# Kernel optimization log

Hardware: AMD Instinct MI355X
Metric: run time of the kernel (lower is better)

Reference implementation:

```python
"""Hybrid decoder layer (1 layer): parallel head groups (Hymba-style) of a chunked causal
gMLP spatial-gating mixer and an mLSTM matrix-memory mixer, sharing one RMSNorm, one
combined input projection and one output projection, followed by a PEER product-key
expert-retrieval channel mixer and a final RMSNorm.

Inputs:  x (BATCH, SEQ, D_MODEL) float32 plus learned parameters (see setup_inputs).
Output:  (BATCH, SEQ, D_MODEL).
"""
import jax, jax.numpy as jnp
from jax import lax
import numpy as np

D_MODEL = 2048
BATCH = 4
SEQ = 8192
DEPTH = 1

EPS = 1e-6
GM_HEADS = 8
GM_HEAD_DIM = 128
GM_W = GM_HEADS * GM_HEAD_DIM
GM_CHUNK = 128
ML_HEADS = 4
ML_QK_DIM = 128
ML_V_DIM = 256
ML_QK_W = ML_HEADS * ML_QK_DIM
ML_W = ML_HEADS * ML_V_DIM
ML_CHUNK = 128
ML_CONV = 4
MIX_W = GM_W + ML_W
SPLITS = [GM_W, GM_W, ML_QK_W, ML_QK_W, ML_W, ML_W, ML_HEADS, ML_HEADS]
PROJ_W = sum(SPLITS)
PEER_HEADS = 8
PEER_QDIM = 128
PEER_HALF = PEER_QDIM // 2
N_KEYS = 128
N_EXPERTS = N_KEYS * N_KEYS
PEER_TOPK = 16
PEER_TOKENS = 128


def rmsnorm(x, g):
    xf = x.astype(jnp.float32)
    y = xf * lax.rsqrt(jnp.mean(xf * xf, axis=-1, keepdims=True) + EPS)
    return (y * g.astype(jnp.float32)).astype(x.dtype)


def head_rmsnorm(y, g, n_heads):
    shp = y.shape
    yh = y.reshape(shp[:-1] + (n_heads, shp[-1] // n_heads))
    return rmsnorm(yh, g.reshape(n_heads, -1)).reshape(shp)


def causal_depthwise_conv(x, w, b):
    c = x.shape[-1]
    y = lax.conv_general_dilated(x, w[:, None, :].astype(x.dtype), window_strides=(1,),
                                 padding=[(w.shape[0] - 1, 0)],
                                 dimension_numbers=("NWC", "WIO", "NWC"),
                                 feature_group_count=c)
    return y + b.astype(x.dtype)


def mlstm_chunk_step(carry, inp):
    """One chunk of the stabilised chunkwise-parallel mLSTM.
    carry: C (B,H,dk,dv), n (B,H,dk), m (B,H) -- stabilised states (true = exp(m)*state)
    inp: q,k (B,H,L,dk), v (B,H,L,dv), ig, lf (B,H,L) log input / log forget gates."""
    C, n, m = carry
    q, k, v, ig, lf = inp
    L = q.shape[2]
    causal = jnp.tril(jnp.ones((L, L), dtype=bool))
    b = jnp.cumsum(lf, axis=-1)
    dmat = b[..., :, None] - b[..., None, :] + ig[..., None, :]
    dmat = jnp.where(causal, dmat, -jnp.inf)
    inter = b + m[..., None]
    m_t = jnp.maximum(inter, jnp.max(dmat, axis=-1))
    w_intra = jnp.exp(dmat - m_t[..., None])
    a_inter = jnp.exp(inter - m_t)
    s = jnp.einsum("bhtd,bhsd->bhts", q, k) * w_intra
    num = jnp.einsum("bhts,bhsv->bhtv", s, v) + a_inter[..., None] * jnp.einsum("bhtd,bhdv->bhtv", q, C)
    den = jnp.sum(s, axis=-1) + a_inter * jnp.einsum("bhtd,bhd->bht", q, n)
    h = num / jnp.maximum(jnp.abs(den), jnp.exp(-m_t))[..., None]
    b_end = b[..., -1]
    g = b_end[..., None] - b + ig
    m_new = jnp.maximum(b_end + m, jnp.max(g, axis=-1))
    ws = jnp.exp(g - m_new[..., None])
    ac = jnp.exp(b_end + m - m_new)
    C_new = ac[..., None, None] * C + jnp.einsum("bhs,bhsd,bhsv->bhdv", ws, k, v)
    n_new = ac[..., None] * n + jnp.einsum("bhs,bhsd->bhd", ws, k)
    return (C_new, n_new, m_new), h


def setup_inputs(seed: int = 0) -> dict:
    key = jax.random.key(seed)
    ks = jax.random.split(key, 24)
    f32 = jnp.float32
    nrm = lambda k, shp, s: jax.random.normal(k, shp, f32) * s
    gain = lambda k, n: 1.0 + 0.02 * jax.random.normal(k, (n,), f32)
    tri = jnp.tril(jnp.ones((GM_CHUNK, GM_CHUNK), f32))
    return {
        "x": jax.random.normal(ks[0], (BATCH, SEQ, D_MODEL), f32),
        "norm1_g": gain(ks[1], D_MODEL),
        "w_in": nrm(ks[2], (D_MODEL, PROJ_W), D_MODEL ** -0.5),
        "gm_vnorm_g": gain(ks[3], GM_W),
        "w_spatial": nrm(ks[4], (GM_HEADS, GM_CHUNK, GM_CHUNK), 0.5 * GM_CHUNK ** -0.5) * tri,
        "b_spatial": 1.0 + 0.01 * jax.random.normal(ks[5], (GM_HEADS, GM_CHUNK), f32),
        "ml_conv_w": nrm(ks[6], (ML_CONV, 2 * ML_QK_W), ML_CONV ** -0.5),
        "ml_conv_b": nrm(ks[7], (2 * ML_QK_W,), 0.01),
        "ml_b_i": nrm(ks[8], (ML_HEADS,), 0.1),
        "ml_b_f": jnp.linspace(3.0, 6.0, ML_HEADS, dtype=f32) + nrm(ks[9], (ML_HEADS,), 0.1),
        "gm_out_g": gain(ks[10], GM_W),
        "ml_out_g": gain(ks[11], ML_W),
        "w_out": nrm(ks[12], (MIX_W, D_MODEL), MIX_W ** -0.5),
        "norm2_g": gain(ks[13], D_MODEL),
        "peer_wq": nrm(ks[14], (D_MODEL, PEER_HEADS * PEER_QDIM), D_MODEL ** -0.5),
        "peer_k1": nrm(ks[15], (PEER_HEADS, N_KEYS, PEER_HALF), PEER_HALF ** -0.5),
        "peer_k2": nrm(ks[16], (PEER_HEADS, N_KEYS, PEER_HALF), PEER_HALF ** -0.5),
        "peer_u": nrm(ks[17], (N_EXPERTS, D_MODEL), D_MODEL ** -0.5),
        "peer_v": nrm(ks[18], (N_EXPERTS, D_MODEL), (PEER_HEADS * PEER_TOPK) ** -0.5),
        "final_g": gain(ks[19], D_MODEL),
    }


def reference(x, norm1_g, w_in, gm_vnorm_g, w_spatial, b_spatial, ml_conv_w, ml_conv_b,
              ml_b_i, ml_b_f, gm_out_g, ml_out_g, w_out, norm2_g, peer_wq, peer_k1,
              peer_k2, peer_u, peer_v, final_g):
    B, S, D = x.shape
    f32 = jnp.float32
    for _layer in range(DEPTH):
        h = rmsnorm(x, norm1_g)
        proj = h @ w_in.astype(h.dtype)
        idx = np.cumsum(SPLITS)[:-1].tolist()
        p_u, p_v, p_q, p_k, p_mv, p_o, p_i, p_f = jnp.split(proj, idx, axis=-1)

        nc_g = S // GM_CHUNK
        u = jax.nn.gelu(p_u)
        vg = rmsnorm(jax.nn.gelu(p_v), gm_vnorm_g)
        vc = vg.reshape(B, nc_g, GM_CHUNK, GM_HEADS, GM_HEAD_DIM)
        causal = jnp.tril(jnp.ones((GM_CHUNK, GM_CHUNK), dtype=bool))
        ws_m = jnp.where(causal, w_spatial, 0.0).astype(vc.dtype)
        mixed = jnp.einsum("hts,bcshd->bcthd", ws_m, vc) + b_spatial.T.astype(vc.dtype)[None, None, :, :, None]
        y_gm = u * mixed.reshape(B, S, GM_W)

        qk = jax.nn.silu(causal_depthwise_conv(jnp.concatenate([p_q, p_k], axis=-1), ml_conv_w, ml_conv_b))
        q, k = jnp.split(qk.astype(f32), 2, axis=-1)
        q = q.reshape(B, S, ML_HEADS, ML_QK_DIM)
        k = k.reshape(B, S, ML_HEADS, ML_QK_DIM) * (ML_QK_DIM ** -0.5)
        v = p_mv.astype(f32).reshape(B, S, ML_HEADS, ML_V_DIM)
        ig = p_i.astype(f32) + ml_b_i.astype(f32)
        lf = jax.nn.log_sigmoid(p_f.astype(f32) + ml_b_f.astype(f32))
        nc_m = S // ML_CHUNK
        to_c = lambda a: jnp.transpose(a.reshape(B, nc_m, ML_CHUNK, ML_HEADS, a.shape[-1]), (1, 0, 3, 2, 4))
        to_cg = lambda a: jnp.transpose(a.reshape(B, nc_m, ML_CHUNK, ML_HEADS), (1, 0, 3, 2))
        init = (jnp.zeros((B, ML_HEADS, ML_QK_DIM, ML_V_DIM), f32),
                jnp.zeros((B, ML_HEADS, ML_QK_DIM), f32),
                jnp.zeros((B, ML_HEADS), f32))
        _, hs = lax.scan(mlstm_chunk_step, init, (to_c(q), to_c(k), to_c(v), to_cg(ig), to_cg(lf)))
        h_ml = jnp.transpose(hs, (1, 0, 3, 2, 4)).reshape(B, S, ML_W).astype(x.dtype)
        y_ml = jax.nn.sigmoid(p_o) * h_ml

        y_mix = jnp.concatenate([head_rmsnorm(y_gm, gm_out_g, GM_HEADS),
                                 head_rmsnorm(y_ml, ml_out_g, ML_HEADS)], axis=-1)
        x = x + y_mix @ w_out.astype(y_mix.dtype)

        h2 = rmsnorm(x, norm2_g)
        T = B * S
        hb = h2.reshape(T // PEER_TOKENS, PEER_TOKENS, D)

        def peer_block(xc):
            qp = (xc @ peer_wq.astype(xc.dtype)).reshape(PEER_TOKENS, PEER_HEADS, PEER_QDIM)
            q1, q2 = qp[..., :PEER_HALF], qp[..., PEER_HALF:]
            s1 = jnp.einsum("thd,hnd->thn", q1, peer_k1.astype(xc.dtype)).astype(f32)
            s2 = jnp.einsum("thd,hnd->thn", q2, peer_k2.astype(xc.dtype)).astype(f32)
            v1, i1 = lax.top_k(s1, PEER_TOPK)
            v2, i2 = lax.top_k(s2, PEER_TOPK)
            cand_s = (v1[..., :, None] + v2[..., None, :]).reshape(PEER_TOKENS, PEER_HEADS, PEER_TOPK * PEER_TOPK)
            cand_i = (i1[..., :, None] * N_KEYS + i2[..., None, :]).reshape(PEER_TOKENS, PEER_HEADS, PEER_TOPK * PEER_TOPK)
            sv, pos = lax.top_k(cand_s, PEER_TOPK)
            eidx = jnp.take_along_axis(cand_i, pos, axis=-1)
            gate = jax.nn.softmax(sv, axis=-1).astype(xc.dtype)
            u_sel = peer_u.astype(xc.dtype)[eidx]
            v_sel = peer_v.astype(xc.dtype)[eidx]
            act = jax.nn.gelu(jnp.einsum("td,thkd->thk", xc, u_sel))
            return jnp.einsum("thk,thkd->td", gate * act, v_sel)

        y_peer = lax.map(peer_block, hb).reshape(B, S, D)
        x = x + y_peer
    return rmsnorm(x, final_g)
```

## Files before the change

### kernel.hip

```cpp
#include <hip/hip_runtime.h>
#include <hip/hip_cooperative_groups.h>
#include <cstdio>
#include <cstdint>
namespace cg = cooperative_groups;
namespace pg8 {
#define PG8_LAS __attribute__((address_space(3)))
typedef unsigned short bf16_t;
typedef short bf16x8 __attribute__((ext_vector_type(8)));
typedef float f32x4 __attribute__((ext_vector_type(4)));
typedef unsigned u32x4 __attribute__((ext_vector_type(4)));
constexpr int BM = 256, BK = 64, HALF = 128, HTB = HALF * BK * 2  , STAGE_BYTES = 8 * HTB, NXCD = 8, WGM = 8;

__host__ __device__ __forceinline__ int lds_byte(int r, int c) { const int st = (r >> 4) * 2 + (c >> 5), rr = r & 15, cc = c & 31, ob = rr * 64 + cc * 2; return st * 1024 + (ob ^ (((ob >> 9) & 1) << 5)); }
__host__ __device__ __forceinline__ void stage_rc(int b, int& R, int& C) { const int st = b / 1024, sb = b % 1024, swz = sb ^ (((sb >> 9) & 1) << 5); R = (st >> 1) * 16 + swz / 64; C = (st & 1) * 32 + (swz % 64) / 2; }
__host__ __device__ __forceinline__ int perm32(int rho) { const int n = rho >> 4, i = rho & 15; return 8 * (i >> 2) + 4 * n + (i & 3); }

struct Unit { int pm, pn; };
struct Gemm { const bf16_t* A; const bf16_t* Bt; int M, N, K; };

struct StaticOrder {
    int nM, nN, nwg, G, c;
    __host__ __device__ void init(int M, int N, int G_, int c_) { nM = M / BM; nN = N / BM; nwg = nM * nN; G = G_; c = c_; }
    __host__ __device__ bool next(int i, Unit& u) const {
        const long L = (long)i * G + c; if (L >= nwg) return false;
// ... 157 lines not shown
constexpr size_t WS_GMAX = WS_BEND + 4096;
constexpr size_t WS_MPREV = WS_GMAX + 4096;
constexpr size_t WS_SELID = WS_MPREV + 4096;
constexpr size_t WS_SELG = WS_SELID + 16777216;
constexpr size_t WS_KB1 = WS_SELG + 16777216;
constexpr size_t WS_KB2 = WS_KB1 + 131072;
constexpr size_t WS_END = WS_KB2 + 131072;

struct Params {
    const float *x, *norm1_g, *w_in, *gm_vnorm_g, *w_spatial, *b_spatial, *ml_conv_w, *ml_conv_b, *ml_b_i, *ml_b_f, *gm_out_g, *ml_out_g, *w_out, *norm2_g,
        *peer_wq, *peer_k1, *peer_k2, *peer_u, *peer_v, *final_g;
    float* out;
    unsigned char* ws;
};

DI float bf2f(unsigned short h) { return __uint_as_float(((unsigned)h) << 16); }
DI float bflo(unsigned w) { return __uint_as_float(w << 16); }
DI float bfhi(unsigned w) { return __uint_as_float(w & 0xffff0000u); }
DI float rcpf_(float x) { return __builtin_amdgcn_rcpf(x); }
DI float sigmoid_(float x) { return rcpf_(1.f + __expf(-x)); }
DI float gelu_t(float x) { const float z = 1.5957691216057308f * (x + 0.044715f * x * x * x); return x * rcpf_(1.f + __expf(-z)); }
DI float wave_sum(float v) {
#pragma unroll
    for (int o = 32; o; o >>= 1) v += __shfl_xor(v, o);
    return v;
}
DI float wave_max(float v) {
#pragma unroll
    for (int o = 32; o; o >>= 1) v = fmaxf(v, __shfl_xor(v, o));
    return v;
// ... 1 lines not shown
DI bf16x8 ld_frag_lds(const LAS unsigned char* p) { return *(const LAS bf16x8*)p; }
#define MFMA16(a, b, c) __builtin_amdgcn_mfma_f32_16x16x32_bf16((a), (b), (c), 0, 0, 0)

struct Epi1 {
    static constexpr bool PERM = true, AFTER_DRAIN = false;
    bf16_t* P; float* pssv;
    DI void operator()(const f32x4 (&acc)[2][2][4][2], const pg8::Unit& u, int wr, int wc, int fr, int fq) const {
        const int row0 = u.pm * 256 + wr * 64 + fr, col0 = u.pn * 256 + wc * 32 + 8 * fq;
        const int mode = u.pn < 8 ? 1 : (u.pn >= 16 ? 2 : 0);
        const bool want_ss = (u.pn >= 4 && u.pn < 8);
#pragma unroll
        for (int ai = 0; ai < 2; ++ai)
#pragma unroll
            for (int m = 0; m < 4; ++m) {
                const int row = row0 + ai * 128 + m * 16;
                bf16_t* rowp = P + (size_t)row * NPROJ + col0;
                float ss = 0.f;
#pragma unroll
                for (int bj = 0; bj < 2; ++bj) {
                    f32x4 v0 = acc[ai][bj][m][0], v1 = acc[ai][bj][m][1];
                    if (mode == 1) {
#pragma unroll
                        for (int j = 0; j < 4; ++j) { v0[j] = gelu_t(v0[j]); v1[j] = gelu_t(v1[j]); ss += v0[j] * v0[j] + v1[j] * v1[j]; }
                    } else if (mode == 2) {
#pragma unroll
                        for (int j = 0; j < 4; ++j) { v0[j] = sigmoid_(v0[j]); v1[j] = sigmoid_(v1[j]); }
                    }
                    u32x4 w; w.x = cvt_pk_bf16(v0[0], v0[1]); w.y = cvt_pk_bf16(v0[2], v0[3]); w.z = cvt_pk_bf16(v1[0], v1[1]); w.w = cvt_pk_bf16(v1[2], v1[3]);
                    *(u32x4*)(rowp + bj * 128) = w;
                }
                if (want_ss) {
                    ss += __shfl_xor(ss, 16); ss += __shfl_xor(ss, 32);
                    if (fq == 0) pssv[(size_t)row * 16 + (u.pn - 4) * 4 + wc] = ss;
                }
            }
    }
};

struct Epi2 {
    static constexpr bool PERM = true, AFTER_DRAIN = false;
    const float* x; bf16_t* x1b; float* pss2;
    DI void operator()(const f32x4 (&acc)[2][2][4][2], const pg8::Unit& u, int wr, int wc, int fr, int fq) const {
        const int row0 = u.pm * 256 + wr * 64 + fr, col0 = u.pn * 256 + wc * 32 + 8 * fq;
#pragma unroll
// ... 41 lines not shown
    }
};

DI void phase0(const Params& p, LAS unsigned char* lds) {
    const int tid = threadIdx.x, lane = tid & 63, wave = tid >> 6;
    bf16_t* XN = (bf16_t*)(p.ws + WS_XN);
    {
        LAS float* scr = (LAS float*)lds + wave * (64 * 65);
        const int gw = blockIdx.x * 8 + wave, nw = gridDim.x * 8;
        for (int it = gw; it < 4096; it += nw) {
            const float* W; bf16_t* WT; int ldw, kt, nt;
            if (it < 2560) { W = p.w_in; WT = (bf16_t*)(p.ws + WS_WINT); ldw = PROJW; kt = it / 80; nt = it % 80; }
            else if (it < 3584) { const int j = it - 2560; W = p.w_out; WT = (bf16_t*)(p.ws + WS_WOUTT); ldw = 2048; kt = j >> 5; nt = j & 31; }
            else { const int j = it - 3584; W = p.peer_wq; WT = (bf16_t*)(p.ws + WS_WQT); ldw = 1024; kt = j >> 4; nt = j & 15; }
            const int k0 = kt * 64, n0 = nt * 64;
#pragma unroll 8
            for (int r = 0; r < 64; ++r) scr[r * 65 + lane] = W[(size_t)(k0 + r) * ldw + n0 + lane] * (it >= 3584 ? p.norm2_g[k0 + r] : 1.f);
            __builtin_amdgcn_fence(__ATOMIC_RELEASE, "wavefront"); __builtin_amdgcn_wave_barrier(); __builtin_amdgcn_fence(__ATOMIC_ACQUIRE, "wavefront");
            const int half = lane >> 5, kk = (lane & 31) * 2;
#pragma unroll 8
            for (int nn = 0; nn < 32; ++nn) {
                const int n = 2 * nn + half; const float a = scr[kk * 65 + n], b = scr[(kk + 1) * 65 + n];
                *(unsigned*)(WT + (size_t)(n0 + n) * 2048 + k0 + kk) = cvt_pk_bf16(a, b);
            }
            __builtin_amdgcn_fence(__ATOMIC_RELEASE, "wavefront"); __builtin_amdgcn_wave_barrier(); __builtin_amdgcn_fence(__ATOMIC_ACQUIRE, "wavefront");
        }
    }
    __syncthreads();
    {
        LAS float* wg = (LAS float*)lds;
        for (int idx = tid; idx < 4096; idx += NTHREADS) {
            const int k = idx >> 1, hf = idx & 1;
            const f32x4 v = *(const f32x4*)(p.w_in + (size_t)k * PROJW + 5120 + hf * 4);
            *(LAS f32x4*)(wg + k * 8 + (k >> 3) * 4 + hf * 4) = v;
        }
        __syncthreads();
        float* IG = (float*)(p.ws + WS_IG); float* LF = (float*)(p.ws + WS_LF);
        for (int row = blockIdx.x * 8 + wave; row < T_TOK; row += gridDim.x * 8) {
            const float* xr = p.x + (size_t)row * DM;
            f32x4 xv[8]; float ss = 0.f;
#pragma unroll
            for (int i = 0; i < 4; ++i) { xv[2 * i] = *(const f32x4*)(xr + i * 512 + lane * 8); xv[2 * i + 1] = *(const f32x4*)(xr + i * 512 + lane * 8 + 4); }
#pragma unroll
            for (int i = 0; i < 8; ++i) ss += (xv[i][0] * xv[i][0] + xv[i][1] * xv[i][1]) + (xv[i][2] * xv[i][2] + xv[i][3] * xv[i][3]);
            ss = wave_sum(ss);
            const float rstd = rsqrtf(ss * (1.f / 2048.f) + EPS);
            f32x4 ga = {0.f, 0.f, 0.f, 0.f}, gb = {0.f, 0.f, 0.f, 0.f};
#pragma unroll
            for (int i = 0; i < 4; ++i) {
                const f32x4 g0 = *(const f32x4*)(p.norm1_g + i * 512 + lane * 8), g1 = *(const f32x4*)(p.norm1_g + i * 512 + lane * 8 + 4);
                const f32x4 h0 = xv[2 * i] * rstd * g0, h1 = xv[2 * i + 1] * rstd * g1;
                u32x4 w; w.x = cvt_pk_bf16(h0[0], h0[1]); w.y = cvt_pk_bf16(h0[2], h0[3]); w.z = cvt_pk_bf16(h1[0], h1[1]); w.w = cvt_pk_bf16(h1[2], h1[3]);
                *(u32x4*)(XN + (size_t)row * DM + i * 512 + lane * 8) = w;
                const LAS float* wb = wg + (i * 512 + lane * 8) * 8 + (i * 64 + lane) * 4;
#pragma unroll
                for (int e = 0; e < 8; ++e) {
                    const float hv = e < 4 ? h0[e & 3] : h1[e & 3];
                    const f32x4 w0 = *(const LAS f32x4*)(wb + e * 8), w1 = *(const LAS f32x4*)(wb + e * 8 + 4);
                    ga = ga + w0 * hv; gb = gb + w1 * hv;
                }
            }
            float zi = 0.f;
#pragma unroll
            for (int j = 0; j < 4; ++j) { const float a = wave_sum(ga[j]), b = wave_sum(gb[j]); zi = (lane == j) ? a : zi; zi = (lane == 4 + j) ? b : zi; }
            if (lane < 4) IG[(size_t)row * 4 + lane] = zi + p.ml_b_i[lane];
            else if (lane < 8) { const float z = zi + p.ml_b_f[lane - 4]; LF[(size_t)row * 4 + lane - 4] = fminf(z, 0.f) - log1pf(__expf(-fabsf(z))); }
        }
    }
    {
        const int nthr = gridDim.x * NTHREADS;
        for (int item = blockIdx.x * NTHREADS + tid; item < 2 * 16384 * 64; item += nthr) {
            const int which = item >> 20, rc = item & 1048575, row = rc >> 6, ch = rc & 63;
            const float* src = (which ? p.peer_v : p.peer_u) + (size_t)row * DM + ch * 32;
            unsigned char* dst = p.ws + (which ? WS_VB : WS_UB) + (size_t)row * 1152;
            f32x4 v[8]; float amax = 0.f;
#pragma unroll
            for (int q = 0; q < 8; ++q) { v[q] = *(const f32x4*)(src + q * 4); amax = fmaxf(amax, fmaxf(fmaxf(fabsf(v[q][0]), fabsf(v[q][1])), fmaxf(fabsf(v[q][2]), fabsf(v[q][3])))); }
            const unsigned sb = cvt_pk_bf16(amax * (1.f / 6.f), 0.f) & 0xffffu;
            float sc = bflo(sb); if (sc == 0.f) sc = 1.f;
            const float inv = 1.f / sc;
            u32x4 w;
#pragma unroll
            for (int d = 0; d < 4; ++d) {
                unsigned r = 0u;
                r = __builtin_amdgcn_cvt_scalef32_pk_fp4_f32(r, v[2 * d][0] * inv, v[2 * d][1] * inv, 1.0f, 0);
                r = __builtin_amdgcn_cvt_scalef32_pk_fp4_f32(r, v[2 * d][2] * inv, v[2 * d][3] * inv, 1.0f, 1);
                r = __builtin_amdgcn_cvt_scalef32_pk_fp4_f32(r, v[2 * d + 1][0] * inv, v[2 * d + 1][1] * inv, 1.0f, 2);
                r = __builtin_amdgcn_cvt_scalef32_pk_fp4_f32(r, v[2 * d + 1][2] * inv, v[2 * d + 1][3] * inv, 1.0f, 3);
                w[d] = r;
            }
            *(u32x4*)(dst + ch * 16) = w;
            *(unsigned short*)(dst + 1024 + ch * 2) = (unsigned short)(sc == 1.f && sb == 0u ? 0x3F80u : sb);
        }
    }
    {
        bf16_t* KB1 = (bf16_t*)(p.ws + WS_KB1); bf16_t* KB2 = (bf16_t*)(p.ws + WS_KB2);
        for (int i = blockIdx.x * NTHREADS + tid; i < 65536 / 4; i += gridDim.x * NTHREADS) {
            const f32x4 a = *(const f32x4*)(p.peer_k1 + i * 4), b = *(const f32x4*)(p.peer_k2 + i * 4);
            u32x2 w; w.x = cvt_pk_bf16(a[0], a[1]); w.y = cvt_pk_bf16(a[2], a[3]); *(u32x2*)(KB1 + i * 4) = w;
            w.x = cvt_pk_bf16(b[0], b[1]); w.y = cvt_pk_bf16(b[2], b[3]); *(u32x2*)(KB2 + i * 4) = w;
        }
    }
}

#define WAVE_LDS_SYNC() do { __builtin_amdgcn_fence(__ATOMIC_RELEASE, "wavefront"); __builtin_amdgcn_wave_barrier(); __builtin_amdgcn_fence(__ATOMIC_ACQUIRE, "wavefront"); } while (0)

DI void stage_T(const bf16_t* src, int ld, int ngroups, LAS unsigned char* dst, int wave, int lane) {
    for (int g = wave; g < ngroups; g += 8) {
        const u32x4 r0 = *(const u32x4*)(src + (size_t)(2 * lane) * ld + g * 8);
        const u32x4 r1 = *(const u32x4*)(src + (size_t)(2 * lane + 1) * ld + g * 8);
#pragma unroll
        for (int w = 0; w < 4; ++w) {
            const unsigned a = r0[w], b = r1[w];
            *(LAS unsigned*)(dst + (g * 8 + 2 * w) * 272 + lane * 4) = (a & 0xffffu) | (b << 16);
            *(LAS unsigned*)(dst + (g * 8 + 2 * w + 1) * 272 + lane * 4) = (a >> 16) | (b & 0xffff0000u);
        }
    }
}

DI void gmlp_bc(const Params& p, LAS unsigned char* lds, int b, int c) {
    const int tid = threadIdx.x, lane = tid & 63, wave = __builtin_amdgcn_readfirstlane(tid >> 6), fr = lane & 15, fq = lane >> 4;
    const int t0 = b * 8192 + c * 128;
    LAS unsigned char* Wl = lds; LAS unsigned char* GvT = lds + 34816; LAS float* rstdv = (LAS float*)(lds + 69632);
    const bf16_t* P = (const bf16_t*)(p.ws + WS_P); bf16_t* YM = (bf16_t*)(p.ws + WS_XN);
    const float* PSSV = (const float*)(p.ws + WS_PSSV);
    __syncthreads();
    if (tid < 128) {
        float ss = 0.f;
#pragma unroll
        for (int i = 0; i < 4; ++i) { const f32x4 v = *(const f32x4*)(PSSV + (size_t)(t0 + tid) * 16 + i * 4); ss += (v[0] + v[1]) + (v[2] + v[3]); }
        rstdv[tid] = rsqrtf(ss * (1.f / 1024.f) + EPS);
    }
    for (int h = 0; h < 8; ++h) {
        __syncthreads();
#pragma unroll
        for (int it = 0; it < 4; ++it) {
            const int e = (it * NTHREADS + tid) * 8, t = e >> 7, s0 = e & 127;
            const float* wp = p.w_spatial + ((size_t)(h * 128 + t)) * 128 + s0;
            const f32x4 a0 = *(const f32x4*)wp, a1 = *(const f32x4*)(wp + 4);
            float v[8];
#pragma unroll
            for (int j = 0; j < 8; ++j) { const float a = j < 4 ? a0[j & 3] : a1[j & 3]; v[j] = (s0 + j <= t) ? a * rstdv[s0 + j] : 0.f; }
            u32x4 w; w.x = cvt_pk_bf16(v[0], v[1]); w.y = cvt_pk_bf16(v[2], v[3]); w.z = cvt_pk_bf16(v[4], v[5]); w.w = cvt_pk_bf16(v[6], v[7]);
            *(LAS u32x4*)(Wl + t * 272 + s0 * 2) = w;
        }
        stage_T(P + (size_t)t0 * NPROJ + 1024 + h * 128, NPROJ, 16, GvT, wave, lane);
        __syncthreads();
        f32x4 acc[8];
#pragma unroll
        for (int n = 0; n < 8; ++n) acc[n] = (f32x4){0.f, 0.f, 0.f, 0.f};
        const int kmax = (16 * wave + 15) >> 5;
#pragma unroll
        for (int kk = 0; kk < 4; ++kk) {
            if (kk <= kmax) {
                const bf16x8 bfrag = ld_frag_lds(Wl + (16 * wave + fr) * 272 + (32 * kk + 8 * fq) * 2);
#pragma unroll
                for (int n = 0; n < 8; ++n) { const bf16x8 afrag = ld_frag_lds(GvT + (16 * n + fr) * 272 + (32 * kk + 8 * fq) * 2); acc[n] = MFMA16(afrag, bfrag, acc[n]); }
            }
        }
        const int t = 16 * wave + fr; const size_t grow = (size_t)(t0 + t);
        const float bsp = p.b_spatial[h * 128 + t];
        float ss = 0.f;
#pragma unroll
        for (int n = 0; n < 8; ++n) {
            const int d0 = 16 * n + 4 * fq;
            const u32x2 uw = *(const u32x2*)(P + grow * NPROJ + h * 128 + d0);
            const f32x4 gv = *(const f32x4*)(p.gm_vnorm_g + h * 128 + d0);
            f32x4 y;
            y[0] = bflo(uw.x) * (gv[0] * acc[n][0] + bsp); y[1] = bfhi(uw.x) * (gv[1] * acc[n][1] + bsp);
            y[2] = bflo(uw.y) * (gv[2] * acc[n][2] + bsp); y[3] = bfhi(uw.y) * (gv[3] * acc[n][3] + bsp);
            ss += (y[0] * y[0] + y[1] * y[1]) + (y[2] * y[2] + y[3] * y[3]);
            acc[n] = y;
        }
        ss += __shfl_xor(ss, 16); ss += __shfl_xor(ss, 32);
        const float rstd = rsqrtf(ss * (1.f / 128.f) + EPS);
#pragma unroll
        for (int n = 0; n < 8; ++n) {
            const int d0 = 16 * n + 4 * fq;
            const f32x4 g = *(const f32x4*)(p.gm_out_g + h * 128 + d0);
            const f32x4 o = acc[n] * rstd * g;
            u32x2 w; w.x = cvt_pk_bf16(o[0], o[1]); w.y = cvt_pk_bf16(o[2], o[3]);
            *(u32x2*)(YM + grow * DM + h * 128 + d0) = w;
        }
    }
}

DI void mlstm_local(const Params& p, LAS unsigned char* lds, int b, int c, int h) {
    const int tid = threadIdx.x, lane = tid & 63, wave = __builtin_amdgcn_readfirstlane(tid >> 6), fr = lane & 15, fq = lane >> 4;
    const int bh = b * 4 + h, t0 = b * 8192 + c * 128;
    LAS unsigned char* KT = lds; LAS unsigned char* VT = lds + 34816; LAS float* wsv = (LAS float*)(lds + 108800);
    const bf16_t* P = (const bf16_t*)(p.ws + WS_P);
    bf16_t* QC = (bf16_t*)(p.ws + WS_QC); bf16_t* KC = (bf16_t*)(p.ws + WS_KC);
    const float* IG = (const float*)(p.ws + WS_IG); const float* LF = (const float*)(p.ws + WS_LF);
    __syncthreads();
    if (wave == 0) {
        const float l0 = LF[(size_t)(t0 + 2 * lane) * 4 + h], l1 = LF[(size_t)(t0 + 2 * lane + 1) * 4 + h];
        const float i0 = IG[(size_t)(t0 + 2 * lane) * 4 + h], i1 = IG[(size_t)(t0 + 2 * lane + 1) * 4 + h];
        float s = l0 + l1;
#pragma unroll
        for (int off = 1; off < 64; off <<= 1) { const float tt = __shfl_up(s, off); if (lane >= off) s += tt; }
        const float b1 = s, b0 = s - l1, bend = __shfl(s, 63);
        const float g0 = bend - b0 + i0, g1 = bend - b1 + i1;
        const float gmax = wave_max(fmaxf(g0, g1));
        wsv[2 * lane] = __expf(g0 - gmax); wsv[2 * lane + 1] = __expf(g1 - gmax);
        if (lane == 0) { ((float*)(p.ws + WS_BEND))[bh * 64 + c] = bend; ((float*)(p.ws + WS_GMAX))[bh * 64 + c] = gmax; }
    }
    __syncthreads();
    for (int g = wave; g < 32; g += 8) {
        const bool isk = g >= 16; const int cgp = (g & 15) * 8;
        const int ch = (isk ? 512 : 0) + h * 128 + cgp;
        const bf16_t* src = P + (isk ? 2560 : 2048) + h * 128 + cgp;
        const int s = 2 * lane;
        float xr[5][8];
#pragma unroll
        for (int dj = 0; dj < 5; ++dj) {
            const int srow = s - 3 + dj;
            u32x4 w = {0u, 0u, 0u, 0u};
            if (c > 0 || srow >= 0) w = *(const u32x4*)(src + (size_t)((long)t0 + srow) * NPROJ);
#pragma unroll
            for (int q = 0; q < 4; ++q) { xr[dj][2 * q] = bflo(w[q]); xr[dj][2 * q + 1] = bfhi(w[q]); }
        }
        float y0[8], y1[8];
        {
            const f32x4 cb0 = *(const f32x4*)(p.ml_conv_b + ch), cb1 = *(const f32x4*)(p.ml_conv_b + ch + 4);
#pragma unroll
            for (int e = 0; e < 8; ++e) { y0[e] = e < 4 ? cb0[e & 3] : cb1[e & 3]; y1[e] = y0[e]; }
#pragma unroll
            for (int j = 0; j < 4; ++j) {
                const f32x4 w0 = *(const f32x4*)(p.ml_conv_w + j * 1024 + ch), w1 = *(const f32x4*)(p.ml_conv_w + j * 1024 + ch + 4);
#pragma unroll
                for (int e = 0; e < 8; ++e) { const float wv = e < 4 ? w0[e & 3] : w1[e & 3]; y0[e] += wv * xr[j][e]; y1[e] += wv * xr[j + 1][e]; }
            }
        }
        const float sc = isk ? 0.08838834764831845f : 1.f;
#pragma unroll
        for (int e = 0; e < 8; ++e) { y0[e] = y0[e] * sigmoid_(y0[e]) * sc; y1[e] = y1[e] * sigmoid_(y1[e]) * sc; }
        bf16_t* dst = (isk ? KC : QC) + (size_t)(t0 + s) * 512 + h * 128 + cgp;
        u32x4 w; w.x = cvt_pk_bf16(y0[0], y0[1]); w.y = cvt_pk_bf16(y0[2], y0[3]); w.z = cvt_pk_bf16(y0[4], y0[5]); w.w = cvt_pk_bf16(y0[6], y0[7]);
        *(u32x4*)dst = w;
        w.x = cvt_pk_bf16(y1[0], y1[1]); w.y = cvt_pk_bf16(y1[2], y1[3]); w.z = cvt_pk_bf16(y1[4], y1[5]); w.w = cvt_pk_bf16(y1[6], y1[7]);
        *(u32x4*)(dst + 512) = w;
        if (isk) {
            const float w0 = wsv[s], w1 = wsv[s + 1];
#pragma unroll
            for (int e = 0; e < 8; ++e) *(LAS unsigned*)(KT + (cgp + e) * 272 + lane * 4) = cvt_pk_bf16(y0[e] * w0, y1[e] * w1);
        }
    }
    stage_T(P + (size_t)t0 * NPROJ + 3072 + h * 256, NPROJ, 32, VT, wave, lane);
    for (int i = tid; i < 1024; i += NTHREADS) { const int r = i >> 6, w = i & 63; *(LAS unsigned*)(VT + (256 + r) * 272 + w * 4) = 0x3F803F80u; }
    __syncthreads();
    bf16x8 af[4];
#pragma unroll
    for (int kk = 0; kk < 4; ++kk) af[kk] = ld_frag_lds(KT + (16 * wave + fr) * 272 + (32 * kk + 8 * fq) * 2);
    float* ST = (float*)(p.ws + WS_ST) + ((size_t)(bh * 64 + c) * 272) * 128;
#pragma unroll
    for (int n = 0; n < 17; ++n) {
        f32x4 acc = {0.f, 0.f, 0.f, 0.f};
#pragma unroll
        for (int kk = 0; kk < 4; ++kk) { const bf16x8 bfr = ld_frag_lds(VT + (16 * n + fr) * 272 + (32 * kk + 8 * fq) * 2); acc = MFMA16(af[kk], bfr, acc); }
        if (n < 16 || fr == 0) *(f32x4*)(ST + (size_t)(16 * n + fr) * 128 + 16 * wave + 4 * fq) = acc;
    }
}

// ... 44 lines not shown
        for (int off = 1; off < 64; off <<= 1) { const float tt = __shfl_up(s, off); if (lane >= off) s += tt; }
        const float b1 = s, b0 = s - l1;
        const float a0 = i0 - b0, a1 = i1 - b1;
        float pm = fmaxf(a0, a1);
#pragma unroll
        for (int off = 1; off < 64; off <<= 1) { const float tt = __shfl_up(pm, off); if (lane >= off) pm = fmaxf(pm, tt); }
        float ex = __shfl_up(pm, 1); if (lane == 0) ex = -3.0e38f;
        Mv[2 * lane] = fmaxf(mprev, fmaxf(ex, a0)); Mv[2 * lane + 1] = fmaxf(mprev, pm);
        av[2 * lane] = a0; av[2 * lane + 1] = a1; bv[2 * lane] = b0; bv[2 * lane + 1] = b1;
    }
#pragma unroll
    for (int it = 0; it < 4; ++it) {
        const int e = (it * NTHREADS + tid) * 8, s = e >> 7, d0 = e & 127;
        *(LAS u32x4*)(Kl + s * 272 + d0 * 2) = *(const u32x4*)(KC + (size_t)(t0 + s) * 512 + h * 128 + d0);
    }
    stage_T(P + (size_t)t0 * NPROJ + 3072 + h * 256, NPROJ, 32, VTe, wave, lane);
    for (int i = tid; i < 1024; i += NTHREADS) { const int r = i >> 6, w = i & 63; *(LAS unsigned*)(VTe + (256 + r) * 272 + w * 4) = 0x3F803F80u; }
    bf16x8 qf[4];
#pragma unroll
    for (int kk = 0; kk < 4; ++kk) qf[kk] = *(const bf16x8*)(QC + (size_t)(t0 + 16 * wave + fr) * 512 + h * 128 + 32 * kk + 8 * fq);
    __syncthreads();
    const int t = 16 * wave + fr; const float Mt = Mv[t];
    const int stmax = wave | 1;
    for (int st = 0; st <= stmax; ++st) {
        f32x4 s4 = {0.f, 0.f, 0.f, 0.f};
#pragma unroll
        for (int kk = 0; kk < 4; ++kk) { const bf16x8 kf = ld_frag_lds(Kl + (16 * st + fr) * 272 + (32 * kk + 8 * fq) * 2); s4 = MFMA16(kf, qf[kk], s4); }
#pragma unroll
        for (int r = 0; r < 4; ++r) { const int s = 16 * st + 4 * fq + r; const float w = (s <= t) ? __expf(av[s] - Mt) : 0.f; s4[r] *= w; }
        u32x2 w; w.x = cvt_pk_bf16(s4[0], s4[1]); w.y = cvt_pk_bf16(s4[2], s4[3]);
        *(LAS u32x2*)(Sl + t * 272 + (16 * st + 4 * fq) * 2) = w;
// ... 15 lines not shown
    for (int kk = 0; kk < 4; ++kk) {
        if (kk <= k2max) {
            const bf16x8 sf = ld_frag_lds(Sl + t * 272 + (32 * kk + 8 * fq) * 2);
#pragma unroll
            for (int n = 0; n < 17; ++n) { const bf16x8 vf = ld_frag_lds(VTe + (16 * n + fr) * 272 + (32 * kk + 8 * fq) * 2); acc[n] = MFMA16(vf, sf, acc[n]); }
        }
    }
    const float den = __shfl(acc[16][0], fr);
    const float mt = bv[t] + Mt;
    const float inv = rcpf_(fmaxf(fabsf(den), __expf(-mt)));
    const size_t grow = (size_t)(t0 + t);
    float ss = 0.f;
#pragma unroll
    for (int n = 0; n < 16; ++n) {
        const int v0 = 16 * n + 4 * fq;
        const u32x2 ow = *(const u32x2*)(P + grow * NPROJ + 4096 + h * 256 + v0);
        f32x4 y;
        y[0] = bflo(ow.x) * acc[n][0] * inv; y[1] = bfhi(ow.x) * acc[n][1] * inv; y[2] = bflo(ow.y) * acc[n][2] * inv; y[3] = bfhi(ow.y) * acc[n][3] * inv;
        ss += (y[0] * y[0] + y[1] * y[1]) + (y[2] * y[2] + y[3] * y[3]);
        acc[n] = y;
    }
    ss += __shfl_xor(ss, 16); ss += __shfl_xor(ss, 32);
    const float rstd = rsqrtf(ss * (1.f / 256.f) + EPS);
#pragma unroll
    for (int n = 0; n < 16; ++n) {
        const int v0 = 16 * n + 4 * fq;
        const f32x4 g = *(const f32x4*)(p.ml_out_g + h * 256 + v0);
        const f32x4 o = acc[n] * rstd * g;
        u32x2 w; w.x = cvt_pk_bf16(o[0], o[1]); w.y = cvt_pk_bf16(o[2], o[3]);
        *(u32x2*)(YM + grow * DM + 1024 + h * 256 + v0) = w;
    }
// ... 251 lines not shown
```

Baseline: 3.212 ms.

## Store projections head-chunk blocked and prefetch/restructure several phase0 and mixer loads

```diff
diff --git a/kernel.hip b/kernel.hip
--- a/kernel.hip
+++ b/kernel.hip
@@ -195,6 +195,7 @@
     unsigned char* ws;
 };
 
+template <int CB, int H, int W> DI size_t p_off(int t, int h, int d) { return (size_t)T_TOK * CB + ((size_t)((t >> 7) * H + h) * 128 + (t & 127)) * W + d; }
 DI float bf2f(unsigned short h) { return __uint_as_float(((unsigned)h) << 16); }
 DI float bflo(unsigned w) { return __uint_as_float(w << 16); }
 DI float bfhi(unsigned w) { return __uint_as_float(w & 0xffff0000u); }
@@ -226,7 +227,8 @@
 #pragma unroll
             for (int m = 0; m < 4; ++m) {
                 const int row = row0 + ai * 128 + m * 16;
-                bf16_t* rowp = P + (size_t)row * NPROJ + col0;
+                const int CB = u.pn < 4 ? 0 : (u.pn < 8 ? 1024 : (u.pn < 10 ? 2048 : (u.pn < 12 ? 2560 : (u.pn < 16 ? 3072 : 4096))));
+                const int lw = u.pn < 12 ? 7 : 8, H = u.pn < 8 ? 8 : 4;
                 float ss = 0.f;
 #pragma unroll
                 for (int bj = 0; bj < 2; ++bj) {
@@ -239,7 +241,10 @@
                         for (int j = 0; j < 4; ++j) { v0[j] = sigmoid_(v0[j]); v1[j] = sigmoid_(v1[j]); }
                     }
                     u32x4 w; w.x = cvt_pk_bf16(v0[0], v0[1]); w.y = cvt_pk_bf16(v0[2], v0[3]); w.z = cvt_pk_bf16(v1[0], v1[1]); w.w = cvt_pk_bf16(v1[2], v1[3]);
-                    *(u32x4*)(rowp + bj * 128) = w;
+                    {
+                        const int cr = col0 + bj * 128 - CB, hh = cr >> lw, d = cr & ((1 << lw) - 1);
+                        *(u32x4*)(P + (size_t)T_TOK * CB + (((size_t)((row >> 7) * H + hh) * 128 + (row & 127)) << lw) + d) = w;
+                    }
                 }
                 if (want_ss) {
                     ss += __shfl_xor(ss, 16); ss += __shfl_xor(ss, 32);
@@ -311,7 +316,7 @@
             else if (it < 3584) { const int j = it - 2560; W = p.w_out; WT = (bf16_t*)(p.ws + WS_WOUTT); ldw = 2048; kt = j >> 5; nt = j & 31; }
             else { const int j = it - 3584; W = p.peer_wq; WT = (bf16_t*)(p.ws + WS_WQT); ldw = 1024; kt = j >> 4; nt = j & 15; }
             const int k0 = kt * 64, n0 = nt * 64;
-#pragma unroll 8
+#pragma unroll 16
             for (int r = 0; r < 64; ++r) scr[r * 65 + lane] = W[(size_t)(k0 + r) * ldw + n0 + lane] * (it >= 3584 ? p.norm2_g[k0 + r] : 1.f);
             __builtin_amdgcn_fence(__ATOMIC_RELEASE, "wavefront"); __builtin_amdgcn_wave_barrier(); __builtin_amdgcn_fence(__ATOMIC_ACQUIRE, "wavefront");
             const int half = lane >> 5, kk = (lane & 31) * 2;
@@ -333,61 +338,85 @@
         }
         __syncthreads();
         float* IG = (float*)(p.ws + WS_IG); float* LF = (float*)(p.ws + WS_LF);
-        for (int row = blockIdx.x * 8 + wave; row < T_TOK; row += gridDim.x * 8) {
-            const float* xr = p.x + (size_t)row * DM;
-            f32x4 xv[8]; float ss = 0.f;
-#pragma unroll
-            for (int i = 0; i < 4; ++i) { xv[2 * i] = *(const f32x4*)(xr + i * 512 + lane * 8); xv[2 * i + 1] = *(const f32x4*)(xr + i * 512 + lane * 8 + 4); }
-#pragma unroll
-            for (int i = 0; i < 8; ++i) ss += (xv[i][0] * xv[i][0] + xv[i][1] * xv[i][1]) + (xv[i][2] * xv[i][2] + xv[i][3] * xv[i][3]);
-            ss = wave_sum(ss);
-            const float rstd = rsqrtf(ss * (1.f / 2048.f) + EPS);
-            f32x4 ga = {0.f, 0.f, 0.f, 0.f}, gb = {0.f, 0.f, 0.f, 0.f};
-#pragma unroll
-            for (int i = 0; i < 4; ++i) {
-                const f32x4 g0 = *(const f32x4*)(p.norm1_g + i * 512 + lane * 8), g1 = *(const f32x4*)(p.norm1_g + i * 512 + lane * 8 + 4);
-                const f32x4 h0 = xv[2 * i] * rstd * g0, h1 = xv[2 * i + 1] * rstd * g1;
-                u32x4 w; w.x = cvt_pk_bf16(h0[0], h0[1]); w.y = cvt_pk_bf16(h0[2], h0[3]); w.z = cvt_pk_bf16(h1[0], h1[1]); w.w = cvt_pk_bf16(h1[2], h1[3]);
-                *(u32x4*)(XN + (size_t)row * DM + i * 512 + lane * 8) = w;
-                const LAS float* wb = wg + (i * 512 + lane * 8) * 8 + (i * 64 + lane) * 4;
-#pragma unroll
-                for (int e = 0; e < 8; ++e) {
-                    const float hv = e < 4 ? h0[e & 3] : h1[e & 3];
-                    const f32x4 w0 = *(const LAS f32x4*)(wb + e * 8), w1 = *(const LAS f32x4*)(wb + e * 8 + 4);
-                    ga = ga + w0 * hv; gb = gb + w1 * hv;
+        for (int row0 = 2 * (blockIdx.x * 8 + wave); row0 < T_TOK; row0 += 2 * gridDim.x * 8) {
+            f32x4 xv[2][8];
+#pragma unroll
+            for (int rr = 0; rr < 2; ++rr) {
+                const float* xr = p.x + (size_t)(row0 + rr) * DM;
+#pragma unroll
+                for (int i = 0; i < 4; ++i) { xv[rr][2 * i] = *(const f32x4*)(xr + i * 512 + lane * 8); xv[rr][2 * i + 1] = *(const f32x4*)(xr + i * 512 + lane * 8 + 4); }
+            }
+#pragma unroll
+            for (int rr = 0; rr < 2; ++rr) {
+                const int row = row0 + rr;
+                float ss = 0.f;
+#pragma unroll
+                for (int i = 0; i < 8; ++i) ss += (xv[rr][i][0] * xv[rr][i][0] + xv[rr][i][1] * xv[rr][i][1]) + (xv[rr][i][2] * xv[rr][i][2] + xv[rr][i][3] * xv[rr][i][3]);
+                ss = wave_sum(ss);
+                const float rstd = rsqrtf(ss * (1.f / 2048.f) + EPS);
+                f32x4 ga = {0.f, 0.f, 0.f, 0.f}, gb = {0.f, 0.f, 0.f, 0.f};
+#pragma unroll
+                for (int i = 0; i < 4; ++i) {
+                    const f32x4 g0 = *(const f32x4*)(p.norm1_g + i * 512 + lane * 8), g1 = *(const f32x4*)(p.norm1_g + i * 512 + lane * 8 + 4);
+                    const f32x4 h0 = xv[rr][2 * i] * rstd * g0, h1 = xv[rr][2 * i + 1] * rstd * g1;
+                    u32x4 w; w.x = cvt_pk_bf16(h0[0], h0[1]); w.y = cvt_pk_bf16(h0[2], h0[3]); w.z = cvt_pk_bf16(h1[0], h1[1]); w.w = cvt_pk_bf16(h1[2], h1[3]);
+                    *(u32x4*)(XN + (size_t)row * DM + i * 512 + lane * 8) = w;
+                    const LAS float* wb = wg + (i * 512 + lane * 8) * 8 + (i * 64 + lane) * 4;
+#pragma unroll
+                    for (int e = 0; e < 8; ++e) {
+                        const float hv = e < 4 ? h0[e & 3] : h1[e & 3];
+                        const f32x4 w0 = *(const LAS f32x4*)(wb + e * 8), w1 = *(const LAS f32x4*)(wb + e * 8 + 4);
+                        ga = ga + w0 * hv; gb = gb + w1 * hv;
+                    }
                 }
-            }
-            float zi = 0.f;
-#pragma unroll
-            for (int j = 0; j < 4; ++j) { const float a = wave_sum(ga[j]), b = wave_sum(gb[j]); zi = (lane == j) ? a : zi; zi = (lane == 4 + j) ? b : zi; }
-            if (lane < 4) IG[(size_t)row * 4 + lane] = zi + p.ml_b_i[lane];
-            else if (lane < 8) { const float z = zi + p.ml_b_f[lane - 4]; LF[(size_t)row * 4 + lane - 4] = fminf(z, 0.f) - log1pf(__expf(-fabsf(z))); }
+                f32x4 m4 = lane < 32 ? ga : gb, s4 = lane < 32 ? gb : ga;
+#pragma unroll
+                for (int j = 0; j < 4; ++j) m4[j] += __shfl_xor(s4[j], 32);
+                const bool up16 = (lane & 16) != 0;
+                float m2a = up16 ? m4[2] : m4[0], m2b = up16 ? m4[3] : m4[1];
+                const float s2a = up16 ? m4[0] : m4[2], s2b = up16 ? m4[1] : m4[3];
+                m2a += __shfl_xor(s2a, 16); m2b += __shfl_xor(s2b, 16);
+                const bool up8 = (lane & 8) != 0;
+                float m1 = up8 ? m2b : m2a; const float s1 = up8 ? m2a : m2b;
+                m1 += __shfl_xor(s1, 8);
+                m1 += __shfl_xor(m1, 4); m1 += __shfl_xor(m1, 2); m1 += __shfl_xor(m1, 1);
+                const int j = ((lane >> 5) << 2) | (((lane >> 4) & 1) << 1) | ((lane >> 3) & 1);
+                if ((lane & 7) == 0) {
+                    if (j < 4) IG[(size_t)row * 4 + j] = m1 + p.ml_b_i[j];
+                    else { const float z = m1 + p.ml_b_f[j - 4]; LF[(size_t)row * 4 + j - 4] = fminf(z, 0.f) - log1pf(__expf(-fabsf(z))); }
+                }
+            }
         }
     }
     {
-        const int nthr = gridDim.x * NTHREADS;
-        for (int item = blockIdx.x * NTHREADS + tid; item < 2 * 16384 * 64; item += nthr) {
-            const int which = item >> 20, rc = item & 1048575, row = rc >> 6, ch = rc & 63;
-            const float* src = (which ? p.peer_v : p.peer_u) + (size_t)row * DM + ch * 32;
-            unsigned char* dst = p.ws + (which ? WS_VB : WS_UB) + (size_t)row * 1152;
-            f32x4 v[8]; float amax = 0.f;
-#pragma unroll
-            for (int q = 0; q < 8; ++q) { v[q] = *(const f32x4*)(src + q * 4); amax = fmaxf(amax, fmaxf(fmaxf(fabsf(v[q][0]), fabsf(v[q][1])), fmaxf(fabsf(v[q][2]), fabsf(v[q][3])))); }
-            const unsigned sb = cvt_pk_bf16(amax * (1.f / 6.f), 0.f) & 0xffffu;
-            float sc = bflo(sb); if (sc == 0.f) sc = 1.f;
-            const float inv = 1.f / sc;
-            u32x4 w;
-#pragma unroll
-            for (int d = 0; d < 4; ++d) {
+        const size_t nthr = (size_t)gridDim.x * NTHREADS, NQ = (size_t)16384 * 512;
+        for (size_t base = (size_t)blockIdx.x * NTHREADS + tid; base < 2 * NQ; base += 4 * nthr) {
+            f32x4 v[4];
+#pragma unroll
+            for (int u = 0; u < 4; ++u) {
+                size_t i = base + u * nthr; if (i >= 2 * NQ) i = base;
+                const int which = i >= NQ; const size_t j = i - (which ? NQ : 0);
+                v[u] = *(const f32x4*)((which ? p.peer_v : p.peer_u) + j * 4);
+            }
+#pragma unroll
+            for (int u = 0; u < 4; ++u) {
+                size_t i = base + u * nthr; if (i >= 2 * NQ) i = base;
+                const int which = i >= NQ; const size_t j = i - (which ? NQ : 0);
+                const int row = (int)(j >> 9), c4 = (int)(j & 511);
+                float amax = fmaxf(fmaxf(fabsf(v[u][0]), fabsf(v[u][1])), fmaxf(fabsf(v[u][2]), fabsf(v[u][3])));
+                amax = fmaxf(amax, __uint_as_float((unsigned)__builtin_amdgcn_update_dpp(0, (int)__float_as_uint(amax), 0xB1, 0xF, 0xF, true)));
+                amax = fmaxf(amax, __uint_as_float((unsigned)__builtin_amdgcn_update_dpp(0, (int)__float_as_uint(amax), 0x4E, 0xF, 0xF, true)));
+                amax = fmaxf(amax, __uint_as_float((unsigned)__builtin_amdgcn_update_dpp(0, (int)__float_as_uint(amax), 0x141, 0xF, 0xF, true)));
+                const unsigned sb = cvt_pk_bf16(amax * (1.f / 6.f), 0.f) & 0xffffu;
+                float sc = bflo(sb); if (sc == 0.f) sc = 1.f;
+                const float inv = 1.f / sc;
                 unsigned r = 0u;
-                r = __builtin_amdgcn_cvt_scalef32_pk_fp4_f32(r, v[2 * d][0] * inv, v[2 * d][1] * inv, 1.0f, 0);
-                r = __builtin_amdgcn_cvt_scalef32_pk_fp4_f32(r, v[2 * d][2] * inv, v[2 * d][3] * inv, 1.0f, 1);
-                r = __builtin_amdgcn_cvt_scalef32_pk_fp4_f32(r, v[2 * d + 1][0] * inv, v[2 * d + 1][1] * inv, 1.0f, 2);
-                r = __builtin_amdgcn_cvt_scalef32_pk_fp4_f32(r, v[2 * d + 1][2] * inv, v[2 * d + 1][3] * inv, 1.0f, 3);
-                w[d] = r;
-            }
-            *(u32x4*)(dst + ch * 16) = w;
-            *(unsigned short*)(dst + 1024 + ch * 2) = (unsigned short)(sc == 1.f && sb == 0u ? 0x3F80u : sb);
+                r = __builtin_amdgcn_cvt_scalef32_pk_fp4_f32(r, v[u][0] * inv, v[u][1] * inv, 1.0f, 0);
+                r = __builtin_amdgcn_cvt_scalef32_pk_fp4_f32(r, v[u][2] * inv, v[u][3] * inv, 1.0f, 1);
+                unsigned char* dst = p.ws + (which ? WS_VB : WS_UB) + (size_t)row * 1152;
+                *(unsigned short*)(dst + c4 * 2) = (unsigned short)(r & 0xffffu);
+                if ((c4 & 7) == 0) *(unsigned short*)(dst + 1024 + (c4 >> 3) * 2) = (unsigned short)(sb == 0u ? 0x3F80u : sb);
+            }
         }
     }
     {
@@ -402,17 +431,30 @@
 
 #define WAVE_LDS_SYNC() do { __builtin_amdgcn_fence(__ATOMIC_RELEASE, "wavefront"); __builtin_amdgcn_wave_barrier(); __builtin_amdgcn_fence(__ATOMIC_ACQUIRE, "wavefront"); } while (0)
 
-DI void stage_T(const bf16_t* src, int ld, int ngroups, LAS unsigned char* dst, int wave, int lane) {
-    for (int g = wave; g < ngroups; g += 8) {
-        const u32x4 r0 = *(const u32x4*)(src + (size_t)(2 * lane) * ld + g * 8);
-        const u32x4 r1 = *(const u32x4*)(src + (size_t)(2 * lane + 1) * ld + g * 8);
+template <int NG> DI void stage_T_load(const bf16_t* src, int ld, u32x4 (&r0)[NG], u32x4 (&r1)[NG], int wave, int lane) {
+#pragma unroll
+    for (int i = 0; i < NG; ++i) {
+        const int g = wave + 8 * i;
+        r0[i] = *(const u32x4*)(src + (size_t)(2 * lane) * ld + g * 8);
+        r1[i] = *(const u32x4*)(src + (size_t)(2 * lane + 1) * ld + g * 8);
+    }
+}
+template <int NG> DI void stage_T_store(const u32x4 (&r0)[NG], const u32x4 (&r1)[NG], LAS unsigned char* dst, int wave, int lane) {
+#pragma unroll
+    for (int i = 0; i < NG; ++i) {
+        const int g = wave + 8 * i;
 #pragma unroll
         for (int w = 0; w < 4; ++w) {
-            const unsigned a = r0[w], b = r1[w];
+            const unsigned a = r0[i][w], b = r1[i][w];
             *(LAS unsigned*)(dst + (g * 8 + 2 * w) * 272 + lane * 4) = (a & 0xffffu) | (b << 16);
             *(LAS unsigned*)(dst + (g * 8 + 2 * w + 1) * 272 + lane * 4) = (a >> 16) | (b & 0xffff0000u);
         }
     }
+}
+template <int NG> DI void stage_T(const bf16_t* src, int ld, LAS unsigned char* dst, int wave, int lane) {
+    u32x4 r0[NG], r1[NG];
+    stage_T_load<NG>(src, ld, r0, r1, wave, lane);
+    stage_T_store<NG>(r0, r1, dst, wave, lane);
 }
 
 DI void gmlp_bc(const Params& p, LAS unsigned char* lds, int b, int c) {
@@ -428,21 +470,25 @@
         for (int i = 0; i < 4; ++i) { const f32x4 v = *(const f32x4*)(PSSV + (size_t)(t0 + tid) * 16 + i * 4); ss += (v[0] + v[1]) + (v[2] + v[3]); }
         rstdv[tid] = rsqrtf(ss * (1.f / 1024.f) + EPS);
     }
+    f32x4 wa[4][2]; u32x4 gr0[2], gr1[2];
+#define GMLP_PREFETCH(hh) do { _Pragma("unroll") for (int it = 0; it < 4; ++it) { const int e = (it * NTHREADS + tid) * 8, t = e >> 7, s0 = e & 127; \
+            const float* wp = p.w_spatial + ((size_t)((hh) * 128 + t)) * 128 + s0; wa[it][0] = *(const f32x4*)wp; wa[it][1] = *(const f32x4*)(wp + 4); } \
+        stage_T_load<2>(P + p_off<1024, 8, 128>(t0, (hh), 0), 128, gr0, gr1, wave, lane); } while (0)
+    GMLP_PREFETCH(0);
     for (int h = 0; h < 8; ++h) {
         __syncthreads();
 #pragma unroll
         for (int it = 0; it < 4; ++it) {
             const int e = (it * NTHREADS + tid) * 8, t = e >> 7, s0 = e & 127;
-            const float* wp = p.w_spatial + ((size_t)(h * 128 + t)) * 128 + s0;
-            const f32x4 a0 = *(const f32x4*)wp, a1 = *(const f32x4*)(wp + 4);
             float v[8];
 #pragma unroll
-            for (int j = 0; j < 8; ++j) { const float a = j < 4 ? a0[j & 3] : a1[j & 3]; v[j] = (s0 + j <= t) ? a * rstdv[s0 + j] : 0.f; }
+            for (int j = 0; j < 8; ++j) { const float a = j < 4 ? wa[it][0][j & 3] : wa[it][1][j & 3]; v[j] = (s0 + j <= t) ? a * rstdv[s0 + j] : 0.f; }
             u32x4 w; w.x = cvt_pk_bf16(v[0], v[1]); w.y = cvt_pk_bf16(v[2], v[3]); w.z = cvt_pk_bf16(v[4], v[5]); w.w = cvt_pk_bf16(v[6], v[7]);
             *(LAS u32x4*)(Wl + t * 272 + s0 * 2) = w;
         }
-        stage_T(P + (size_t)t0 * NPROJ + 1024 + h * 128, NPROJ, 16, GvT, wave, lane);
+        stage_T_store<2>(gr0, gr1, GvT, wave, lane);
         __syncthreads();
+        if (h + 1 < 8) GMLP_PREFETCH(h + 1);
         f32x4 acc[8];
 #pragma unroll
         for (int n = 0; n < 8; ++n) acc[n] = (f32x4){0.f, 0.f, 0.f, 0.f};
@@ -461,7 +507,7 @@
 #pragma unroll
         for (int n = 0; n < 8; ++n) {
             const int d0 = 16 * n + 4 * fq;
-            const u32x2 uw = *(const u32x2*)(P + grow * NPROJ + h * 128 + d0);
+            const u32x2 uw = *(const u32x2*)(P + p_off<0, 8, 128>(t0 + t, h, d0));
             const f32x4 gv = *(const f32x4*)(p.gm_vnorm_g + h * 128 + d0);
             f32x4 y;
             y[0] = bflo(uw.x) * (gv[0] * acc[n][0] + bsp); y[1] = bfhi(uw.x) * (gv[1] * acc[n][1] + bsp);
@@ -489,7 +535,17 @@
     const bf16_t* P = (const bf16_t*)(p.ws + WS_P);
     bf16_t* QC = (bf16_t*)(p.ws + WS_QC); bf16_t* KC = (bf16_t*)(p.ws + WS_KC);
     const float* IG = (const float*)(p.ws + WS_IG); const float* LF = (const float*)(p.ws + WS_LF);
+    LAS float* cwl = (LAS float*)(lds + 109312);
     __syncthreads();
+    u32x4 xw[2][5];
+#define CONV_LOAD(half) do { _Pragma("unroll") for (int gi = 0; gi < 2; ++gi) { const int g = wave + 8 * (gi + 2 * (half)); const int cgp = (g & 15) * 8; \
+        _Pragma("unroll") for (int dj = 0; dj < 5; ++dj) { const int srow = 2 * lane - 3 + dj; xw[gi][dj] = (u32x4){0u, 0u, 0u, 0u}; \
+            if (c > 0 || srow >= 0) xw[gi][dj] = *(const u32x4*)(P + ((half) ? p_off<2560, 4, 128>(t0 + srow, h, cgp) : p_off<2048, 4, 128>(t0 + srow, h, cgp))); } } } while (0)
+    CONV_LOAD(0);
+    for (int idx = tid; idx < 1280; idx += NTHREADS) {
+        const int j = idx >> 8, cc = idx & 255, ch = (cc >= 128 ? 512 : 0) + h * 128 + (cc & 127);
+        cwl[idx] = j < 4 ? p.ml_conv_w[j * 1024 + ch] : p.ml_conv_b[ch];
+    }
     if (wave == 0) {
         const float l0 = LF[(size_t)(t0 + 2 * lane) * 4 + h], l1 = LF[(size_t)(t0 + 2 * lane + 1) * 4 + h];
         const float i0 = IG[(size_t)(t0 + 2 * lane) * 4 + h], i1 = IG[(size_t)(t0 + 2 * lane + 1) * 4 + h];
@@ -503,30 +559,33 @@
         if (lane == 0) { ((float*)(p.ws + WS_BEND))[bh * 64 + c] = bend; ((float*)(p.ws + WS_GMAX))[bh * 64 + c] = gmax; }
     }
     __syncthreads();
-    for (int g = wave; g < 32; g += 8) {
-        const bool isk = g >= 16; const int cgp = (g & 15) * 8;
-        const int ch = (isk ? 512 : 0) + h * 128 + cgp;
-        const bf16_t* src = P + (isk ? 2560 : 2048) + h * 128 + cgp;
+#pragma unroll
+    for (int gi4 = 0; gi4 < 4; ++gi4) {
+        const int gi = gi4 & 1;
+        if (gi4 == 2) CONV_LOAD(1);
+        const int g = wave + 8 * gi4; const bool isk = gi4 >= 2; const int cgp = (g & 15) * 8;
+        const int cc0 = (isk ? 128 : 0) + cgp;
         const int s = 2 * lane;
-        float xr[5][8];
-#pragma unroll
-        for (int dj = 0; dj < 5; ++dj) {
-            const int srow = s - 3 + dj;
-            u32x4 w = {0u, 0u, 0u, 0u};
-            if (c > 0 || srow >= 0) w = *(const u32x4*)(src + (size_t)((long)t0 + srow) * NPROJ);
-#pragma unroll
-            for (int q = 0; q < 4; ++q) { xr[dj][2 * q] = bflo(w[q]); xr[dj][2 * q + 1] = bfhi(w[q]); }
-        }
         float y0[8], y1[8];
         {
-            const f32x4 cb0 = *(const f32x4*)(p.ml_conv_b + ch), cb1 = *(const f32x4*)(p.ml_conv_b + ch + 4);
+            const f32x4 cb0 = *(const LAS f32x4*)(cwl + 1024 + cc0), cb1 = *(const LAS f32x4*)(cwl + 1024 + cc0 + 4);
 #pragma unroll
             for (int e = 0; e < 8; ++e) { y0[e] = e < 4 ? cb0[e & 3] : cb1[e & 3]; y1[e] = y0[e]; }
 #pragma unroll
-            for (int j = 0; j < 4; ++j) {
-                const f32x4 w0 = *(const f32x4*)(p.ml_conv_w + j * 1024 + ch), w1 = *(const f32x4*)(p.ml_conv_w + j * 1024 + ch + 4);
-#pragma unroll
-                for (int e = 0; e < 8; ++e) { const float wv = e < 4 ? w0[e & 3] : w1[e & 3]; y0[e] += wv * xr[j][e]; y1[e] += wv * xr[j + 1][e]; }
+            for (int j = 0; j < 5; ++j) {
+                float xr[8];
+#pragma unroll
+                for (int q = 0; q < 4; ++q) { xr[2 * q] = bflo(xw[gi][j][q]); xr[2 * q + 1] = bfhi(xw[gi][j][q]); }
+                if (j < 4) {
+                    const f32x4 w0 = *(const LAS f32x4*)(cwl + j * 256 + cc0), w1 = *(const LAS f32x4*)(cwl + j * 256 + cc0 + 4);
+#pragma unroll
+                    for (int e = 0; e < 8; ++e) y0[e] += (e < 4 ? w0[e & 3] : w1[e & 3]) * xr[e];
+                }
+                if (j > 0) {
+                    const f32x4 w0 = *(const LAS f32x4*)(cwl + (j - 1) * 256 + cc0), w1 = *(const LAS f32x4*)(cwl + (j - 1) * 256 + cc0 + 4);
+#pragma unroll
+                    for (int e = 0; e < 8; ++e) y1[e] += (e < 4 ? w0[e & 3] : w1[e & 3]) * xr[e];
+                }
             }
         }
         const float sc = isk ? 0.08838834764831845f : 1.f;
@@ -543,7 +602,7 @@
             for (int e = 0; e < 8; ++e) *(LAS unsigned*)(KT + (cgp + e) * 272 + lane * 4) = cvt_pk_bf16(y0[e] * w0, y1[e] * w1);
         }
     }
-    stage_T(P + (size_t)t0 * NPROJ + 3072 + h * 256, NPROJ, 32, VT, wave, lane);
+    stage_T<4>(P + p_off<3072, 4, 256>(t0, h, 0), 256, VT, wave, lane);
     for (int i = tid; i < 1024; i += NTHREADS) { const int r = i >> 6, w = i & 63; *(LAS unsigned*)(VT + (256 + r) * 272 + w * 4) = 0x3F803F80u; }
     __syncthreads();
     bf16x8 af[4];
@@ -618,7 +677,7 @@
         const int e = (it * NTHREADS + tid) * 8, s = e >> 7, d0 = e & 127;
         *(LAS u32x4*)(Kl + s * 272 + d0 * 2) = *(const u32x4*)(KC + (size_t)(t0 + s) * 512 + h * 128 + d0);
     }
-    stage_T(P + (size_t)t0 * NPROJ + 3072 + h * 256, NPROJ, 32, VTe, wave, lane);
+    stage_T<4>(P + p_off<3072, 4, 256>(t0, h, 0), 256, VTe, wave, lane);
     for (int i = tid; i < 1024; i += NTHREADS) { const int r = i >> 6, w = i & 63; *(LAS unsigned*)(VTe + (256 + r) * 272 + w * 4) = 0x3F803F80u; }
     bf16x8 qf[4];
 #pragma unroll
@@ -664,7 +723,7 @@
 #pragma unroll
     for (int n = 0; n < 16; ++n) {
         const int v0 = 16 * n + 4 * fq;
-        const u32x2 ow = *(const u32x2*)(P + grow * NPROJ + 4096 + h * 256 + v0);
+        const u32x2 ow = *(const u32x2*)(P + p_off<4096, 4, 256>(t0 + t, h, v0));
         f32x4 y;
         y[0] = bflo(ow.x) * acc[n][0] * inv; y[1] = bfhi(ow.x) * acc[n][1] * inv; y[2] = bflo(ow.y) * acc[n][2] * inv; y[3] = bfhi(ow.y) * acc[n][3] * inv;
         ss += (y[0] * y[0] + y[1] * y[1]) + (y[2] * y[2] + y[3] * y[3]);
```

Result: no change. 3.206 ms (-0.2%).
